# Optimization experiments

Measured on AMD Instinct MI355X. Metric: run time of the kernel, lower is better.

Reference implementation:

```python
import math
import jax, jax.numpy as jnp
from jax import lax

D_MODEL = 1024
BATCH = 8
SEQ = 2048
DEPTH = 1
DEC_BATCH = 128
DEC_SEQ = 1

GM_CHUNK = 128
GM_GROUPS = 4
GM_GROUP_DIM = 128
GM_WIDTH = GM_GROUPS * GM_GROUP_DIM
SSD_HEADS = 16
SSD_HEAD_DIM = 64
SSD_INNER = SSD_HEADS * SSD_HEAD_DIM
SSD_GROUPS = 2
SSD_STATE = 128
SSD_CONV = 4
SSD_CHUNK = 128
SSD_CONV_DIM = SSD_INNER + 2 * SSD_GROUPS * SSD_STATE
MEM_LEN = 256
XA_HEADS = 4
XA_HEAD_DIM = 128
XA_WIDTH = XA_HEADS * XA_HEAD_DIM
N_BRANCH = 3
D_FF = 4 * D_MODEL
EPS = 1e-6
IN_PROJ_DIM = 2 * GM_WIDTH + SSD_INNER + SSD_CONV_DIM + SSD_HEADS + XA_WIDTH + N_BRANCH * D_MODEL


def rmsnorm(x, w):
    xf = x.astype(jnp.float32)
    y = xf * lax.rsqrt(jnp.mean(xf * xf, axis=-1, keepdims=True) + EPS)
    return (y * w.astype(jnp.float32)).astype(x.dtype)


def layernorm(x, w, b):
    xf = x.astype(jnp.float32)
    mu = jnp.mean(xf, axis=-1, keepdims=True)
    xc = xf - mu
    y = xc * lax.rsqrt(jnp.mean(xc * xc, axis=-1, keepdims=True) + EPS)
    return (y * w.astype(jnp.float32) + b.astype(jnp.float32)).astype(x.dtype)


def pad_seq(t, mult):
    n_pad = (-t.shape[1]) % mult
    return jnp.pad(t, [(0, 0), (0, n_pad)] + [(0, 0)] * (t.ndim - 2))


def split_points():
    sizes = (2 * GM_WIDTH, SSD_INNER, SSD_CONV_DIM, SSD_HEADS, XA_WIDTH, N_BRANCH * D_MODEL)
    pts, acc = [], 0
    for s in sizes[:-1]:
        acc += s
        pts.append(acc)
    return pts


def gmlp_mix(uv, ln_w, ln_b, w_s, b_s):
    u, v = jnp.split(uv, 2, axis=-1)
    v = layernorm(v, ln_w, ln_b)
    b, L, _ = v.shape
    vc = pad_seq(v, GM_CHUNK)
    n_c = vc.shape[1] // GM_CHUNK
    vc = vc.reshape(b, n_c, GM_CHUNK, GM_GROUPS, GM_GROUP_DIM)
    causal = jnp.tril(jnp.ones((GM_CHUNK, GM_CHUNK), dtype=bool))
    ws = jnp.where(causal[None], w_s, 0).astype(v.dtype)
    mixed = jnp.einsum('gts,bcsgd->bctgd', ws, vc) + b_s.T.astype(v.dtype)[None, None, :, :, None]
    mixed = mixed.reshape(b, n_c * GM_CHUNK, GM_WIDTH)[:, :L]
    return u * mixed, v


def causal_conv(prev, u, w, bias):
    full = jnp.concatenate([prev.astype(u.dtype), u], axis=1)
    L = u.shape[1]
    out = full[:, 0:L] * w[0]
    for k in range(1, SSD_CONV):
        out = out + full[:, k:k + L] * w[k]
    return out + bias, full[:, L:]


def ssd_chunked(x, dt, A, bm, cm, h0):
    b, L = x.shape[:2]
    E = SSD_HEADS // SSD_GROUPS
    Q = SSD_CHUNK
    x, dt, bm, cm = (pad_seq(t, Q) for t in (x, dt, bm, cm))
    n_c = x.shape[1] // Q
    x = x.reshape(b, n_c, Q, SSD_GROUPS, E, SSD_HEAD_DIM)
    dt = dt.reshape(b, n_c, Q, SSD_GROUPS, E)
    bm = bm.reshape(b, n_c, Q, SSD_GROUPS, SSD_STATE)
    cm = cm.reshape(b, n_c, Q, SSD_GROUPS, SSD_STATE)
    acum = jnp.cumsum(dt * A.reshape(SSD_GROUPS, E), axis=2)
    xdt = x * dt[..., None]
    seg = acum[:, :, :, None] - acum[:, :, None, :]
    causal = jnp.tril(jnp.ones((Q, Q), dtype=bool))[:, :, None, None]
    decay = jnp.exp(jnp.where(causal, seg, -jnp.inf))
    cb = jnp.einsum('bcign,bcjgn->bcijg', cm, bm)
    y_diag = jnp.einsum('bcijg,bcijge,bcjgep->bcigep', cb, decay, xdt)
    decay_end = jnp.exp(acum[:, :, -1:] - acum)
    states = jnp.einsum('bcjgn,bcjge,bcjgep->bcgepn', bm, decay_end, xdt)
    chunk_decay = jnp.exp(acum[:, :, -1])

    def step(h, inp):
        s, d = inp
        return h * d[..., None, None] + s, h

    h_init = h0.reshape(b, SSD_GROUPS, E, SSD_HEAD_DIM, SSD_STATE)
    h_final, h_prev = lax.scan(step, h_init, (jnp.moveaxis(states, 1, 0), jnp.moveaxis(chunk_decay, 1, 0)))
    h_prev = jnp.moveaxis(h_prev, 0, 1)
    y_off = jnp.einsum('bcign,bcgepn,bcige->bcigep', cm, h_prev, jnp.exp(acum))
    y = (y_diag + y_off).reshape(b, n_c * Q, SSD_HEADS, SSD_HEAD_DIM)[:, :L]
    return y, h_final.reshape(b, SSD_HEADS, SSD_HEAD_DIM, SSD_STATE)


def mem_kv(mem, mem_norm_w, w_k, w_v):
    b = mem.shape[0]
    mn = rmsnorm(mem, mem_norm_w)
    k = (mn @ w_k).reshape(b, MEM_LEN, XA_HEADS, XA_HEAD_DIM)
    v = (mn @ w_v).reshape(b, MEM_LEN, XA_HEADS, XA_HEAD_DIM)
    return k, v


def mem_attend(q, k, v):
    s = jnp.einsum('blhd,bmhd->bhlm', q, k).astype(jnp.float32) * (XA_HEAD_DIM ** -0.5)
    p = jax.nn.softmax(s, axis=-1).astype(v.dtype)
    o = jnp.einsum('bhlm,bmhd->blhd', p, v)
    return o.reshape(q.shape[0], q.shape[1], XA_WIDTH)


def decoder_block(h, conv_prev, ssm_prev, mem_k, mem_v,
                  norm_mix_w, w_in, gm_ln_w, gm_ln_b, gm_ws, gm_bs,
                  conv_w, conv_b, dt_bias, a_log, d_skip, ssd_norm_w,
                  w_br_gm, w_br_ssd, w_br_xa, w_out, norm_ffn_w, w_up, w_down):
    b, L, _ = h.shape
    f32 = jnp.float32
    xn = rmsnorm(h, norm_mix_w)
    proj = xn @ w_in
    gm_uv, z, xbc, dt_raw, q, gate_raw = jnp.split(proj, split_points(), axis=-1)
    gm_out, gm_v = gmlp_mix(jax.nn.gelu(gm_uv, approximate=False), gm_ln_w, gm_ln_b, gm_ws, gm_bs)
    xbc, conv_new = causal_conv(conv_prev, xbc, conv_w, conv_b)
    xbc = jax.nn.silu(xbc)
    xs, bm, cm = jnp.split(xbc, [SSD_INNER, SSD_INNER + SSD_GROUPS * SSD_STATE], axis=-1)
    xs_h = xs.reshape(b, L, SSD_HEADS, SSD_HEAD_DIM).astype(f32)
    dt = jax.nn.softplus(dt_raw.astype(f32) + dt_bias.astype(f32))
    A = -jnp.exp(a_log.astype(f32))
    y, ssm_new = ssd_chunked(xs_h, dt, A,
                             bm.reshape(b, L, SSD_GROUPS, SSD_STATE).astype(f32),
                             cm.reshape(b, L, SSD_GROUPS, SSD_STATE).astype(f32),
                             ssm_prev.astype(f32))
    y = y + xs_h * d_skip.astype(f32)[:, None]
    y = y.reshape(b, L, SSD_INNER).astype(h.dtype) * jax.nn.silu(z)
    y = rmsnorm(y.reshape(b, L, SSD_GROUPS, SSD_INNER // SSD_GROUPS),
                ssd_norm_w.reshape(SSD_GROUPS, SSD_INNER // SSD_GROUPS)).reshape(b, L, SSD_INNER)
    xa = mem_attend(q.reshape(b, L, XA_HEADS, XA_HEAD_DIM), mem_k, mem_v)
    gates = jax.nn.sigmoid(gate_raw.astype(f32)).astype(h.dtype).reshape(b, L, N_BRANCH, D_MODEL)
    merged = (gates[:, :, 0] * (gm_out @ w_br_gm)
              + gates[:, :, 1] * (y @ w_br_ssd)
              + gates[:, :, 2] * (xa @ w_br_xa))
    h = h + merged @ w_out
    hn = rmsnorm(h, norm_ffn_w)
    h = h + jnp.square(jax.nn.relu(hn @ w_up)) @ w_down
    return h, conv_new, ssm_new, gm_v


def setup_inputs(seed: int = 0) -> dict:
    key = jax.random.key(seed)
    ks = jax.random.split(key, 40)
    f32 = jnp.float32

    def nrm(k, shape, scale):
        return jax.random.normal(k, shape, f32) * scale

    Ld = DEPTH
    dt0 = jnp.exp(jax.random.uniform(ks[12], (Ld, SSD_HEADS), f32, math.log(1e-3), math.log(1e-1)))
    return {
        "x_prompt": nrm(ks[0], (BATCH, SEQ, D_MODEL), 1.0),
        "x_sample": nrm(ks[1], (DEC_BATCH, DEC_SEQ, D_MODEL), 1.0),
        "mem_prompt": nrm(ks[2], (BATCH, MEM_LEN, D_MODEL), 1.0),
        "cache_mem_k": nrm(ks[3], (Ld, DEC_BATCH, MEM_LEN, XA_HEADS, XA_HEAD_DIM), 1.0),
        "cache_mem_v": nrm(ks[4], (Ld, DEC_BATCH, MEM_LEN, XA_HEADS, XA_HEAD_DIM), 1.0),
        "state_conv": nrm(ks[5], (Ld, DEC_BATCH, SSD_CONV - 1, SSD_CONV_DIM), 1.0),
        "state_ssm": nrm(ks[6], (Ld, DEC_BATCH, SSD_HEADS, SSD_HEAD_DIM, SSD_STATE), 0.1),
        "norm_mix_w": 1.0 + nrm(ks[7], (Ld, D_MODEL), 0.02),
        "w_in": nrm(ks[8], (Ld, D_MODEL, IN_PROJ_DIM), D_MODEL ** -0.5),
        "gm_ln_w": 1.0 + nrm(ks[9], (Ld, GM_WIDTH), 0.02),
        "gm_ln_b": nrm(ks[10], (Ld, GM_WIDTH), 0.02),
        "gm_ws": nrm(ks[11], (Ld, GM_GROUPS, GM_CHUNK, GM_CHUNK), 0.5 * GM_CHUNK ** -0.5),
        "gm_bs": 1.0 + nrm(ks[13], (Ld, GM_GROUPS, GM_CHUNK), 0.02),
        "conv_w": nrm(ks[14], (Ld, SSD_CONV, SSD_CONV_DIM), SSD_CONV ** -0.5),
        "conv_b": nrm(ks[15], (Ld, SSD_CONV_DIM), 0.02),
        "dt_bias": dt0 + jnp.log(-jnp.expm1(-dt0)),
        "a_log": jnp.log(jax.random.uniform(ks[16], (Ld, SSD_HEADS), f32, 1.0, 16.0)),
        "d_skip": 1.0 + nrm(ks[17], (Ld, SSD_HEADS), 0.02),
        "ssd_norm_w": 1.0 + nrm(ks[18], (Ld, SSD_INNER), 0.02),
        "mem_norm_w": 1.0 + nrm(ks[19], (Ld, D_MODEL), 0.02),
        "w_mem_k": nrm(ks[20], (Ld, D_MODEL, XA_WIDTH), D_MODEL ** -0.5),
        "w_mem_v": nrm(ks[21], (Ld, D_MODEL, XA_WIDTH), D_MODEL ** -0.5),
        "w_br_gm": nrm(ks[22], (Ld, GM_WIDTH, D_MODEL), GM_WIDTH ** -0.5),
        "w_br_ssd": nrm(ks[23], (Ld, SSD_INNER, D_MODEL), SSD_INNER ** -0.5),
        "w_br_xa": nrm(ks[24], (Ld, XA_WIDTH, D_MODEL), XA_WIDTH ** -0.5),
        "w_out": nrm(ks[25], (Ld, D_MODEL, D_MODEL), D_MODEL ** -0.5),
        "norm_ffn_w": 1.0 + nrm(ks[26], (Ld, D_MODEL), 0.02),
        "w_up": nrm(ks[27], (Ld, D_MODEL, D_FF), D_MODEL ** -0.5),
        "w_down": nrm(ks[28], (Ld, D_FF, D_MODEL), D_FF ** -0.5),
# ... rest of the reference not shown
```

## Files before the change

### kernel.hip

```cpp
#include <hip/hip_runtime.h>
#include <hip/hip_cooperative_groups.h>
#include <cstdio>
namespace cg = cooperative_groups;

typedef unsigned short u16;
typedef short bf16x8 __attribute__((ext_vector_type(8)));
typedef float f32x4 __attribute__((ext_vector_type(4)));
typedef float f32x2 __attribute__((ext_vector_type(2)));
typedef unsigned u32x2 __attribute__((ext_vector_type(2)));
typedef unsigned u32x4 __attribute__((ext_vector_type(4)));

constexpr int TP = 16384, TS = 128, T = TP + TS;
constexpr float EPS = 1e-6f;
constexpr int NTHREADS = 512;
constexpr int DYN_LDS = 159744;

constexpr size_t OFF_WIN = 0;
constexpr size_t OFF_WKV = OFF_WIN + 14680064;
constexpr size_t OFF_WGM = OFF_WKV + 2097152;
constexpr size_t OFF_WSSD = OFF_WGM + 1048576;
constexpr size_t OFF_WXA = OFF_WSSD + 2097152;
constexpr size_t OFF_WOUT = OFF_WXA + 1048576;
constexpr size_t OFF_WUP = OFF_WOUT + 2097152;
constexpr size_t OFF_WDN = OFF_WUP + 8388608;
// ... 42 lines not shown
__device__ __forceinline__ float silu_f(float x) { return x * __builtin_amdgcn_rcpf(1.f + __builtin_amdgcn_exp2f(-1.4426950409f * x)); }
__device__ __forceinline__ float sigm_f(float x) { return __builtin_amdgcn_rcpf(1.f + __builtin_amdgcn_exp2f(-1.4426950409f * x)); }
__device__ __forceinline__ float gelu_f(float v) {
  const float av = fabsf(v), t = __builtin_amdgcn_rcpf(av * 0.2316418882f + 1.0f);
  float q = t * 0.5307027145f + (-0.7265760135f); q = q * t + 0.7107068705f; q = q * t + (-0.142248368f); q = q * t + 0.127414796f; q = q * t;
  const float e = __builtin_amdgcn_exp2f((v * v) * (-0.72134752044f));
  const float m = v * (q * e), r = v - m;
  return v < 0.f ? m : r;
}
__device__ __forceinline__ float softplus_f(float x) { return fmaxf(x, 0.f) + log1pf(__expf(-fabsf(x))); }
__device__ __forceinline__ int lane_fresh() { int l; asm volatile("v_mbcnt_lo_u32_b32 %0, -1, 0\n\tv_mbcnt_hi_u32_b32 %0, -1, %0" : "=v"(l)); return l; }
__device__ __forceinline__ float shfl_xor_f(float v, int mask) { const int l = lane_fresh(); return __int_as_float(__builtin_amdgcn_ds_bpermute((l ^ mask) << 2, __float_as_int(v))); }
__device__ __forceinline__ float shfl_idx_f(float v, int src) { return __int_as_float(__builtin_amdgcn_ds_bpermute(src << 2, __float_as_int(v))); }
__device__ __forceinline__ float wave_sum(float v) {
#pragma unroll
  for (int o = 32; o >= 1; o >>= 1) v += shfl_xor_f(v, o);
  return v;
}
__device__ __forceinline__ float wave_max(float v) {
#pragma unroll
  for (int o = 32; o >= 1; o >>= 1) v = fmaxf(v, shfl_xor_f(v, o));
  return v;
}
__device__ __forceinline__ f32x4 ld_nt(const float* p) { return __builtin_nontemporal_load((const f32x4*)p); }
__device__ __forceinline__ void st_nt(float* p, f32x4 v) { __builtin_nontemporal_store(v, (f32x4*)p); }
#define MFMA16(a, b, c) __builtin_amdgcn_mfma_f32_16x16x32_bf16((a), (b), (c), 0, 0, 0)


#define XB_TMO      128
#define XB_XCNT(j)  (256  + 64 * (j))
#define XB_XSUB(j)  (1280 + 64 * (j))
#define XB_XGEN(j)  (2304 + 64 * (j))
#define XB_TOP      3328
#define XB_TOPGEN   3392
#define XB_SPIN_CAP (1u << 20)
#define LAS __attribute__((address_space(3)))
__device__ __forceinline__ unsigned xb_ld(unsigned* p) { return __hip_atomic_load(p, __ATOMIC_RELAXED, __HIP_MEMORY_SCOPE_AGENT); }
__device__ __forceinline__ unsigned xb_add(unsigned* p, unsigned v) { return __hip_atomic_fetch_add(p, v, __ATOMIC_RELAXED, __HIP_MEMORY_SCOPE_AGENT); }
__device__ __forceinline__ unsigned xb_xcc_id() { return (unsigned)__builtin_amdgcn_s_getreg((3 << 11) | 20) & 0xFu; }
#define XB_SPIN(cond, bar) do { unsigned _sp = 0; while (cond) { __builtin_amdgcn_s_sleep(1); \
    if ((++_sp & 255u) == 0u) { if (xb_ld(&(bar)[XB_TMO])) break; if (_sp > XB_SPIN_CAP) { atomicAdd(&(bar)[XB_TMO], 1u); break; } } } } while (0)
__shared__ uint4 xb_words;
__device__ __forceinline__ void xcd_barrier_complete(unsigned* bar, unsigned x, unsigned& nloc, unsigned& nx) {
  const unsigned G = gridDim.x;
  unsigned sum, cnt, mine, sp = 0u;
  for (;;) {
    sum = 0u; cnt = 0u; mine = 0u;
#pragma unroll
// ... 160 lines not shown
#pragma unroll
  for (int w = 0; w < 8; ++w) s += *(const f32x4*)(part + ((i * 8 + w) * 64 + lane) * 4);
  return s;
}

struct TJob { const float* src; const float* ks; u16* dst; int ldsrc, col0, k0, K, n0; };
__device__ __forceinline__ TJob tjob_decode(const Params& p, int i) {
  TJob j; char* ws = p.ws; j.ks = nullptr;
  if (i < 1792) { int kt = i & 15, ntl = i >> 4; j.src = p.in[8]; j.ldsrc = 7184; j.K = 1024; j.k0 = kt * 64; j.n0 = ntl * 64; j.col0 = j.n0 + (j.n0 >= 3584 ? 16 : 0); j.dst = (u16*)(ws + OFF_WIN); }
  else if ((i -= 1792) < 128) { int kt = i & 15, ntl = i >> 4; j.src = p.in[20]; j.ldsrc = 512; j.K = 1024; j.k0 = kt * 64; j.col0 = ntl * 64; j.n0 = (ntl >> 1) * 256 + (ntl & 1) * 64; j.dst = (u16*)(ws + OFF_WKV); }
  else if ((i -= 128) < 128) { int kt = i & 15, ntl = i >> 4; j.src = p.in[21]; j.ldsrc = 512; j.K = 1024; j.k0 = kt * 64; j.col0 = ntl * 64; j.n0 = (ntl >> 1) * 256 + 128 + (ntl & 1) * 64; j.dst = (u16*)(ws + OFF_WKV); }
  else if ((i -= 128) < 128) { int kt = i & 7, ntl = i >> 3; j.src = p.in[22]; j.ldsrc = 1024; j.K = 512; j.k0 = kt * 64; j.col0 = ntl * 64; j.n0 = j.col0; j.dst = (u16*)(ws + OFF_WGM); }
  else if ((i -= 128) < 256) { int kt = i & 15, ntl = i >> 4; j.src = p.in[23]; j.ldsrc = 1024; j.K = 1024; j.k0 = kt * 64; j.col0 = ntl * 64; j.n0 = j.col0; j.dst = (u16*)(ws + OFF_WSSD); j.ks = p.in[18]; }
  else if ((i -= 256) < 128) { int kt = i & 7, ntl = i >> 3; j.src = p.in[24]; j.ldsrc = 1024; j.K = 512; j.k0 = kt * 64; j.col0 = ntl * 64; j.n0 = j.col0; j.dst = (u16*)(ws + OFF_WXA); }
  else if ((i -= 128) < 256) { int kt = i & 15, ntl = i >> 4; j.src = p.in[25]; j.ldsrc = 1024; j.K = 1024; j.k0 = kt * 64; j.col0 = ntl * 64; j.n0 = j.col0; j.dst = (u16*)(ws + OFF_WOUT); }
  else if ((i -= 256) < 1024) { int kt = i & 15, ntl = i >> 4; j.src = p.in[27]; j.ldsrc = 4096; j.K = 1024; j.k0 = kt * 64; j.col0 = ntl * 64; j.n0 = j.col0; j.dst = (u16*)(ws + OFF_WUP); j.ks = p.in[26]; }
  else { i -= 1024; int kt = i & 63, ntl = i >> 6; j.src = p.in[28]; j.ldsrc = 1024; j.K = 4096; j.k0 = kt * 64; j.col0 = ntl * 64; j.n0 = j.col0; j.dst = (u16*)(ws + OFF_WDN); }
  return j;
}
__device__ __forceinline__ void ttile_load(const TJob& j, int tid, f32x4 (&v)[2]) {
#pragma unroll
  for (int i = 0; i < 2; ++i) {
    const int kk = (tid >> 4) + 32 * i, nn = (tid & 15) * 4;
    v[i] = ld_nt(j.src + (size_t)(j.k0 + kk) * j.ldsrc + j.col0 + nn);
    if (j.ks) v[i] = v[i] * j.ks[j.k0 + kk];
  }
}
__device__ __forceinline__ void ttile_store(const TJob& j, int tid, const f32x4 (&v)[2]) {
  float* tile = (float*)g_shm;
  __syncthreads();
#pragma unroll
  for (int i = 0; i < 2; ++i) {
    const int kk = (tid >> 4) + 32 * i, nn = (tid & 15) * 4;
    tile[kk * 65 + nn] = v[i][0]; tile[kk * 65 + nn + 1] = v[i][1]; tile[kk * 65 + nn + 2] = v[i][2]; tile[kk * 65 + nn + 3] = v[i][3];
  }
  __syncthreads();
  {
    const int nn = tid >> 3, k8 = (tid & 7) * 8;
    u32x4 w;
    w.x = cvt_pk(tile[(k8 + 0) * 65 + nn], tile[(k8 + 1) * 65 + nn]); w.y = cvt_pk(tile[(k8 + 2) * 65 + nn], tile[(k8 + 3) * 65 + nn]);
    w.z = cvt_pk(tile[(k8 + 4) * 65 + nn], tile[(k8 + 5) * 65 + nn]); w.w = cvt_pk(tile[(k8 + 6) * 65 + nn], tile[(k8 + 7) * 65 + nn]);
    *(u32x4*)(j.dst + (size_t)(j.n0 + nn) * j.K + j.k0 + k8) = w;
  }
}

__device__ __forceinline__ void phaseA(const Params& p, const int wv, const int rep) {
  const int lane = lane_fresh(), wid = wv, tid = wv * 64 + lane;
// ... 52 lines not shown
  }
  u16* WSB = (u16*)(ws + OFF_WSB);
  for (int i = blockIdx.x * NTHREADS + tid; i < 65536; i += gridDim.x * NTHREADS) {
    int s = i & 127, tt = (i >> 7) & 127;
    WSB[i] = f2bf(s <= tt ? p.in[11][i] : 0.f);
  }
  for (int i = blockIdx.x * NTHREADS + tid; i < 128 * 3072; i += gridDim.x * NTHREADS) {
    int b = i / 3072, rem = i - b * 3072;
    p.out[O_CONVS + (size_t)b * 4608 + rem] = p.in[5][(size_t)b * 4608 + 1536 + rem];
  }
}

template <int SEC> __device__ __forceinline__ void epiB(const Params& p, int row, int col, f32x4 v) {
  char* ws = p.ws;
  if (SEC == 0) { f32x4 o = {gelu_f(v[0]), gelu_f(v[1]), gelu_f(v[2]), gelu_f(v[3])}; *(u32x2*)((u16*)(ws + OFF_UV) + (size_t)row * 1024 + col) = pack4(o); }
  else if (SEC == 1) { f32x4 o = {silu_f(v[0]), silu_f(v[1]), silu_f(v[2]), silu_f(v[3])}; *(u32x2*)((u16*)(ws + OFF_ZS) + (size_t)row * 1024 + (col - 1024)) = pack4(o); }
  else if (SEC == 2) {
    int c = col - 2048;
    *(u32x2*)((u16*)(ws + OFF_XBC) + (size_t)row * 1536 + c) = pack4(v);
    if (row >= TP) { *(f32x4*)(p.out + O_CONVS + (size_t)(row - TP) * 4608 + 3072 + c) = v; }
    else { int pos = row & 2047; if (pos >= 2045) *(f32x4*)(p.out + O_CONVP + (size_t)(row >> 11) * 4608 + (pos - 2045) * 1536 + c) = v; }
  }
  else if (SEC == 3) { *(u32x2*)((u16*)((char*)p.out + OOFF_Q) + (size_t)row * 512 + (col - 3584)) = pack4(v); }
  else if (SEC == 4) { f32x4 o = {sigm_f(v[0]), sigm_f(v[1]), sigm_f(v[2]), sigm_f(v[3])}; *(u32x2*)((u16*)(ws + OFF_GATE) + (size_t)row * 3072 + (col - 4096)) = pack4(o); }
  else {
    if (col < 512) {
      st_nt(p.out + O_MEMK + (size_t)row * 512 + col, v);
      *(u32x2*)((u16*)(ws + OFF_KP) + (size_t)row * 512 + col) = pack4(v);
    } else {
      int c = col - 512;
      st_nt(p.out + O_MEMV + (size_t)row * 512 + c, v);
      int b = row >> 8, mm = row & 255, hh = c >> 7, d = c & 127;
      int x = mm & 31, pos = (mm & ~31) + 8 * ((x >> 2) & 3) + 4 * (x >> 4) + (x & 3);
      u16* vt = (u16*)(ws + OFF_VT) + ((size_t)(b * 4 + hh) * 128 + d) * 256 + pos;
      vt[0] = f2bf(v[0]); vt[256] = f2bf(v[1]); vt[512] = f2bf(v[2]); vt[768] = f2bf(v[3]);
    }
  }
}
__device__ __forceinline__ int secB(int col) { return col < 1024 ? 0 : col < 2048 ? 1 : col < 3584 ? 2 : col < 4096 ? 3 : 4; }

__device__ __forceinline__ void phaseB(const Params& p, const int wv, const int rep) {
  const int wid = wv, wr = wid >> 2, wc = wid & 3;
  char* ws = p.ws;
  const u16* XN = (const u16*)((char*)p.out + OOFF_XN);
  {
    const u16* WIN = (const u16*)(ws + OFF_WIN);
    int t_ = blockIdx.x;
    const int tend = 1792 * rep;
    Acc acc;
    if (t_ < tend) {
      const int t = t_ >= 1792 ? t_ - 1792 : t_;
      kloop_t<1, true>(XN + (size_t)((t & 63) * 256) * 1024, 1024, WIN + (size_t)((t >> 6) * 256) * 1024, 1024, 1024, acc, wv);
    }
    while (t_ < tend) {
// ... 62 lines not shown
  u16* h_l = xw_l + 64 * 136;
  float* acum_l = (float*)(h_l + 64 * 136);
  float* dt_l = acum_l + 128;
  const u16* XBC = (const u16*)(ws + OFF_XBC);
  const u16* ZS = (const u16*)(ws + OFF_ZS);
  const float* DT = (const float*)(ws + OFF_DT);
  u16* Y = (u16*)((char*)p.out + OOFF_XN);
  float* YPS = (float*)(ws + OFF_YPS);
  const float Ah = -__expf(p.in[16][h]);
  const float Dh = p.in[17][h];
  const float* convw = p.in[13];
  const float* convb = p.in[14];
  const int cc = tid & 31, rg = tid >> 5;
  const int colbc = (cc < 16) ? (1024 + g * 128 + cc * 8) : (1280 + g * 128 + (cc - 16) * 8);
  const int xc = tid & 7, xr = tid >> 3;
  const int colx = h * 64 + xc * 8;
  const int j0 = rg * 8;
  f32x4 hacc[4];
#pragma unroll
  for (int pb = 0; pb < 4; ++pb) hacc[pb] = (f32x4){0.f, 0.f, 0.f, 0.f};
  u32x4 u[11], ux[5];
  float a0 = 0.f, a1 = 0.f;
#define SSD_PREFETCH(cn) do { const int t0n = b * 2048 + (cn) * 128; \
    _Pragma("unroll") for (int i_ = 0; i_ < 11; ++i_) { const int j_ = j0 - 3 + i_; const bool ok_ = ((cn) > 0) | (j_ >= 0); \
      u[i_] = *(const u32x4*)(XBC + (size_t)(t0n + (ok_ ? j_ : 0)) * 1536 + colbc); const unsigned m_ = ok_ ? 0xffffffffu : 0u; \
      u[i_].x &= m_; u[i_].y &= m_; u[i_].z &= m_; u[i_].w &= m_; } \
    _Pragma("unroll") for (int k_ = 0; k_ < 5; ++k_) { const int j_ = 2 * xr - 3 + k_; const bool ok_ = ((cn) > 0) | (j_ >= 0); \
      ux[k_] = *(const u32x4*)(XBC + (size_t)(t0n + (ok_ ? j_ : 0)) * 1536 + colx); const unsigned m_ = ok_ ? 0xffffffffu : 0u; \
      ux[k_].x &= m_; ux[k_].y &= m_; ux[k_].z &= m_; ux[k_].w &= m_; } \
    if (wid == 0) { a0 = DT[(size_t)(t0n + 2 * lane) * 16 + h]; a1 = DT[(size_t)(t0n + 2 * lane + 1) * 16 + h]; } } while (0)
  SSD_PREFETCH(0);
#pragma unroll 1
  for (int c = 0; c < 16; ++c) {
    const int t0 = b * 2048 + c * 128;
    __syncthreads();
#pragma unroll
    for (int pb = 0; pb < 4; ++pb) *(u32x2*)(h_l + (pb * 16 + fr) * 136 + wid * 16 + fq * 4) = pack4(hacc[pb]);
    if (wid == 0) {
      dt_l[2 * lane] = a0; dt_l[2 * lane + 1] = a1;
      float s = (a0 + a1) * Ah;
#pragma unroll
      for (int o = 1; o < 64; o <<= 1) { float v = shfl_idx_f(s, (lane - o) & 63); if (lane >= o) s += v; }
      acum_l[2 * lane + 1] = s; acum_l[2 * lane] = s - a1 * Ah;
    }
    {
      float w[4][8], bias[8];
#pragma unroll
      for (int k = 0; k < 4; ++k) { f32x4 w0 = *(const f32x4*)(convw + k * 1536 + colbc), w1 = *(const f32x4*)(convw + k * 1536 + colbc + 4);
        w[k][0] = w0[0]; w[k][1] = w0[1]; w[k][2] = w0[2]; w[k][3] = w0[3]; w[k][4] = w1[0]; w[k][5] = w1[1]; w[k][6] = w1[2]; w[k][7] = w1[3]; }
      { f32x4 b0 = *(const f32x4*)(convb + colbc), b1 = *(const f32x4*)(convb + colbc + 4);
        bias[0] = b0[0]; bias[1] = b0[1]; bias[2] = b0[2]; bias[3] = b0[3]; bias[4] = b1[0]; bias[5] = b1[1]; bias[6] = b1[2]; bias[7] = b1[3]; }
      unsigned outp[8][4];
// ... 73 lines not shown
#pragma unroll
    for (int r2 = 0; r2 < 2; ++r2) {
      int pp = (tid >> 4) + 32 * r2, jc = tid & 15;
      u32x4 xv = *(const u32x4*)(xT_l + pp * 136 + jc * 8);
      float wj[8];
#pragma unroll
      for (int e = 0; e < 8; ++e) wj[e] = dt_l[jc * 8 + e] * __expf(alast - acum_l[jc * 8 + e]);
      u32x4 ov;
      ov.x = cvt_pk(bflo(xv.x) * wj[0], bfhi(xv.x) * wj[1]); ov.y = cvt_pk(bflo(xv.y) * wj[2], bfhi(xv.y) * wj[3]);
      ov.z = cvt_pk(bflo(xv.z) * wj[4], bfhi(xv.z) * wj[5]); ov.w = cvt_pk(bflo(xv.w) * wj[6], bfhi(xv.w) * wj[7]);
      *(u32x4*)(xw_l + pp * 136 + jc * 8) = ov;
    }
    __syncthreads();
    {
      const int i = wid * 16 + fr;
      const float ai = acum_l[i];
#pragma unroll
      for (int jb = 0; jb < 8; ++jb) {
        f32x4 gv = {0.f, 0.f, 0.f, 0.f};
        if (jb <= wid) {
          f32x4 aj = *(const f32x4*)(acum_l + jb * 16 + fq * 4);
          f32x4 dj = *(const f32x4*)(dt_l + jb * 16 + fq * 4);
#pragma unroll
          for (int e = 0; e < 4; ++e) { int j = jb * 16 + fq * 4 + e; gv[e] = (j <= i) ? cb[jb][e] * __expf(ai - aj[e]) * dj[e] : 0.f; }
        }
        *(u32x2*)(G_l + i * 136 + jb * 16 + fq * 4) = pack4(gv);
      }
    }
    __syncthreads();
    {
      const int i = wid * 16 + fr, tok = t0 + i;
      const float ea = __expf(acum_l[i]);
      float ss = 0.f;
      bf16x8 gf[4];
#pragma unroll
      for (int ks = 0; ks < 4; ++ks) gf[ks] = *(const bf16x8*)(G_l + (wid * 16 + fr) * 136 + ks * 32 + fq * 8);
#pragma unroll
      for (int pb = 0; pb < 4; ++pb) {
        f32x4 y = {0.f, 0.f, 0.f, 0.f};
#pragma unroll
        for (int ks = 0; ks < 4; ++ks) { bf16x8 hf = *(const bf16x8*)(h_l + (pb * 16 + fr) * 136 + ks * 32 + fq * 8); y = MFMA16(hf, cf[ks], y); }
        y = y * ea;
#pragma unroll
        for (int ks = 0; ks < 4; ++ks) {
          if (ks <= (wid >> 1)) {
            bf16x8 xf = *(const bf16x8*)(xT_l + (pb * 16 + fr) * 136 + ks * 32 + fq * 8);
            y = MFMA16(xf, gf[ks], y);
// ... 7 lines not shown
      }
      ss += shfl_xor_f(ss, 16); ss += shfl_xor_f(ss, 32);
      if (fq == 0) { YPS[(size_t)tok * 32 + g * 16 + (h & 7) * 2] = ss; YPS[(size_t)tok * 32 + g * 16 + (h & 7) * 2 + 1] = 0.f; }
    }
    {
      const float dl = __expf(alast);
      bf16x8 btf[4];
#pragma unroll
      for (int ks = 0; ks < 4; ++ks) btf[ks] = *(const bf16x8*)(BT_l + (wid * 16 + fr) * 136 + ks * 32 + fq * 8);
#pragma unroll
      for (int pb = 0; pb < 4; ++pb) {
        hacc[pb] = hacc[pb] * dl;
#pragma unroll
        for (int ks = 0; ks < 4; ++ks) {
          bf16x8 xwf = *(const bf16x8*)(xw_l + (pb * 16 + fr) * 136 + ks * 32 + fq * 8);
          hacc[pb] = MFMA16(btf[ks], xwf, hacc[pb]);
        }
      }
    }
  }
#undef SSD_PREFETCH
#pragma unroll
  for (int pb = 0; pb < 4; ++pb)
    st_nt(p.out + O_SSMP + ((size_t)(b * 16 + h) * 64 + pb * 16 + fr) * 128 + wid * 16 + fq * 4, hacc[pb]);
}

__device__ __forceinline__ void memkv_tile(const Params& p, int item, const int wv, unsigned* bar) {
  const int wid = wv, wr = wid >> 2, wc = wid & 3;
  const int h = item & 3, b = item >> 2;
  char* ws = p.ws;
  Acc acc; ACC_ZERO(acc);
  kloop((const u16*)(ws + OFF_MN) + (size_t)(b * 256) * 1024, 1024, (const u16*)(ws + OFF_WKV) + (size_t)(h * 256) * 1024, 1024, 1024, acc, wv);
  ACC_FOREACH({
    const int row = b * 256 + rrow;
    const int col = (rcol < 128) ? (h * 128 + rcol) : (512 + h * 128 + rcol - 128);
    epiB<5>(p, row, col, v);
  });
  asm volatile("s_waitcnt vmcnt(0)" ::: "memory");
  __syncthreads();
  if (wv == 0) { if (lane_fresh() == 0) { __builtin_amdgcn_fence(__ATOMIC_RELEASE, "agent"); asm volatile("s_waitcnt vmcnt(0)" ::: "memory"); (void)xb_add(&bar[6144 + item * 16], 1u); } }
}

__device__ __forceinline__ void attn_prompt_item(const Params& p, int item, const int wv, unsigned* bar) {
  const int lane = lane_fresh(), wid = wv, tid = wv * 64 + lane, fr = lane & 15, fq = lane >> 4;
  const int qt = item & 7, h = (item >> 3) & 3, b = item >> 5;
  char* ws = p.ws;
  u16* K_l = (u16*)g_shm;
// ... 25 lines not shown
#pragma unroll
  for (int mb = 0; mb < 16; ++mb) {
    s[mb][0] = (f32x4){0.f, 0.f, 0.f, 0.f}; s[mb][1] = (f32x4){0.f, 0.f, 0.f, 0.f};
#pragma unroll
    for (int ks = 0; ks < 4; ++ks) {
      bf16x8 kf = *(const bf16x8*)(K_l + (mb * 16 + fr) * 136 + ks * 32 + fq * 8);
      s[mb][0] = MFMA16(kf, qf[0][ks], s[mb][0]);
      s[mb][1] = MFMA16(kf, qf[1][ks], s[mb][1]);
    }
  }
  const float cexp = 0.08838834764831845f * 1.4426950408889634f;
  float inv[2];
  bf16x8 pf[2][8];
#pragma unroll
  for (int qb = 0; qb < 2; ++qb) {
    float mx = -1e30f;
#pragma unroll
    for (int mb = 0; mb < 16; ++mb) mx = fmaxf(mx, fmaxf(fmaxf(s[mb][qb][0], s[mb][qb][1]), fmaxf(s[mb][qb][2], s[mb][qb][3])));
    mx = fmaxf(mx, shfl_xor_f(mx, 16)); mx = fmaxf(mx, shfl_xor_f(mx, 32));
    float sum = 0.f;
#pragma unroll
    for (int mb = 0; mb < 16; ++mb)
#pragma unroll
      for (int e = 0; e < 4; ++e) { float pv = exp2f((s[mb][qb][e] - mx) * cexp); s[mb][qb][e] = pv; sum += pv; }
    sum += shfl_xor_f(sum, 16); sum += shfl_xor_f(sum, 32);
    inv[qb] = 1.f / sum;
#pragma unroll
    for (int st = 0; st < 8; ++st) {
      u32x2 lo = pack4(s[2 * st][qb]), hi = pack4(s[2 * st + 1][qb]);
      u32x4 w = {lo.x, lo.y, hi.x, hi.y};
      pf[qb][st] = __builtin_bit_cast(bf16x8, w);
    }
  }
  f32x4 o[8][2];
#pragma unroll
  for (int db = 0; db < 8; ++db) { o[db][0] = (f32x4){0.f, 0.f, 0.f, 0.f}; o[db][1] = (f32x4){0.f, 0.f, 0.f, 0.f}; }
#pragma unroll
  for (int st = 0; st < 8; ++st)
#pragma unroll
    for (int db = 0; db < 8; ++db) {
      bf16x8 vf = *(const bf16x8*)(VT_l + (db * 16 + fr) * 264 + st * 32 + fq * 8);
      o[db][0] = MFMA16(vf, pf[0][st], o[db][0]);
      o[db][1] = MFMA16(vf, pf[1][st], o[db][1]);
    }
#pragma unroll
  for (int qb = 0; qb < 2; ++qb)
#pragma unroll
// ... 99 lines not shown
  u16* Y = (u16*)((char*)p.out + OOFF_XN);
  float* YPS = (float*)(ws + OFF_YPS);
  const float* sc = p.in[5] + (size_t)b * 4608;
  const float* convw = p.in[13];
  const float* convb = p.in[14];
  auto conv1 = [&](int col) -> float {
    float o = convb[col] + convw[col] * sc[col] + convw[1536 + col] * sc[1536 + col] + convw[3072 + col] * sc[3072 + col]
            + convw[4608 + col] * bf2f(XBC[(size_t)tok * 1536 + col]);
    return silu_f(o);
  };
  const float x = conv1(h * 64 + lane);
  const int n4 = (lane & 31) * 4, hf = lane >> 5;
  float Bv[4], Cv[4];
#pragma unroll
  for (int e = 0; e < 4; ++e) { Bv[e] = conv1(1024 + g * 128 + n4 + e); Cv[e] = conv1(1280 + g * 128 + n4 + e); }
  const float dt = DT[(size_t)tok * 16 + h];
  const float dA = __expf(-dt * __expf(p.in[16][h]));
  const float* st = p.in[6] + ((size_t)(b * 16 + h) * 64) * 128;
  float* so = p.out + O_SSMS + ((size_t)(b * 16 + h) * 64) * 128;
  float ymine = 0.f;
#pragma unroll 8
  for (int r = 0; r < 32; ++r) {
    const int pp = 2 * r + hf;
    f32x4 hv = ld_nt(st + (size_t)pp * 128 + n4);
    const float xp = shfl_idx_f(x, pp) * dt;
    f32x4 hn;
    float yp = 0.f;
#pragma unroll
    for (int e = 0; e < 4; ++e) { hn[e] = dA * hv[e] + xp * Bv[e]; yp += hn[e] * Cv[e]; }
    st_nt(so + (size_t)pp * 128 + n4, hn);
#pragma unroll
    for (int o = 16; o >= 1; o >>= 1) yp += shfl_xor_f(yp, o);
    if ((lane & 31) == r) ymine = yp;
  }
  const int pm = 2 * (lane & 31) + hf;
  const float xm = shfl_idx_f(x, pm);
  const float zs = bf2f(ZS[(size_t)tok * 1024 + h * 64 + pm]);
  const float yg = (ymine + xm * p.in[17][h]) * zs;
  float ss = wave_sum(yg * yg);
  Y[(size_t)tok * 1024 + h * 64 + pm] = f2bf(yg);
  if (lane == 0) { YPS[(size_t)tok * 32 + g * 16 + (h & 7) * 2] = ss; YPS[(size_t)tok * 32 + g * 16 + (h & 7) * 2 + 1] = 0.f; }
}

__device__ __forceinline__ void attn_sample_item(const Params& p, int item, const int wv) {
  const int lane = lane_fresh(), wid = wv, tid = wv * 64 + lane;
  const int h = item & 3, b = item >> 2, tok = TP + b;
  float* sc_l = (float*)g_shm;
  float* red_l = sc_l + 256;
  u16* Q = (u16*)((char*)p.out + OOFF_Q);
  const float* Kc = p.in[3] + ((size_t)b * 256 * 4 + h) * 128;
  const float* Vc = p.in[4] + ((size_t)b * 256 * 4 + h) * 128;
  const int vdch = tid & 31, vmg = tid >> 5;
  f32x4 vreg[16];
#pragma unroll
  for (int i = 0; i < 16; ++i) vreg[i] = ld_nt(Vc + (size_t)(vmg * 16 + i) * 512 + vdch * 4);
  __syncthreads();
  {
    const int dch = lane & 15, ksub = lane >> 4;
    u32x4 qw = *(const u32x4*)(Q + (size_t)tok * 512 + h * 128 + dch * 8);
    float q[8] = {bflo(qw.x), bfhi(qw.x), bflo(qw.y), bfhi(qw.y), bflo(qw.z), bfhi(qw.z), bflo(qw.w), bfhi(qw.w)};
#pragma unroll
    for (int it = 0; it < 8; ++it) {
      const int mm = wid * 32 + it * 4 + ksub;
      f32x4 k0 = ld_nt(Kc + (size_t)mm * 512 + dch * 8), k1 = ld_nt(Kc + (size_t)mm * 512 + dch * 8 + 4);
      float d = q[0] * k0[0] + q[1] * k0[1] + q[2] * k0[2] + q[3] * k0[3] + q[4] * k1[0] + q[5] * k1[1] + q[6] * k1[2] + q[7] * k1[3];
      d += shfl_xor_f(d, 1); d += shfl_xor_f(d, 2); d += shfl_xor_f(d, 4); d += shfl_xor_f(d, 8);
      if (dch == 0) sc_l[mm] = d * 0.08838834764831845f;
    }
  }
  __syncthreads();
  float pv[4];
  {
    float mx = -1e30f;
#pragma unroll
    for (int i = 0; i < 4; ++i) { pv[i] = sc_l[lane + 64 * i]; mx = fmaxf(mx, pv[i]); }
    mx = wave_max(mx);
    float sum = 0.f;
#pragma unroll
    for (int i = 0; i < 4; ++i) { pv[i] = __expf(pv[i] - mx); sum += pv[i]; }
    sum = wave_sum(sum);
    const float inv = 1.f / sum;
#pragma unroll
    for (int i = 0; i < 4; ++i) pv[i] *= inv;
  }
  __syncthreads();
  if (wid == 0) {
#pragma unroll
// ... 77 lines not shown
      const int lane_e = lane_fresh(), fr = lane_e & 15, fq = lane_e >> 4;
      const int r0 = brow + wr * 64 + fr, c0 = bcol + wc * 32 + fq * 4;
      u32x2 gq[2][4], dq[2][4];
#define D_LOAD(g, buf) do { const int row_ = r0 + ((g) >> 2) * 128 + ((g) & 3) * 16; \
        _Pragma("unroll") for (int q = 0; q < 4; ++q) { const int col_ = c0 + (q >> 1) * 128 + (q & 1) * 16; \
          gq[buf][q] = (u32x2){0x3f803f80u, 0x3f803f80u}; dq[buf][q] = (u32x2){0x3f803f80u, 0x3f803f80u}; \
          if (br != 1) gq[buf][q] = *(const u32x2*)(GATE + (size_t)row_ * 3072 + gnum + col_); \
          if (br == 0 || br == 2) dq[buf][q] = *(const u32x2*)(GATE + (size_t)row_ * 3072 + gden + col_); } } while (0)
      D_LOAD(0, 0);
      if (br < 3) { const u16 *An, *Bn; int ldn; opnd(br + 1, An, Bn, ldn); kloop_t<1, false>(An, ldn, Bn, ldn, 512, acc, wv); }
#pragma unroll
      for (int g = 0; g < 8; ++g) {
        if (g < 7) D_LOAD(g + 1, (g + 1) & 1);
        __builtin_amdgcn_sched_barrier(0);
        const int ai = g >> 2, m = g & 3, rrow = ai * 128 + wr * 64 + m * 16 + fr, row_ = brow + rrow;
        const float rs0 = rs_l[rrow * 2], rs1 = rs_l[rrow * 2 + 1];
        const float rsc = (br == 0) ? __builtin_amdgcn_rcpf(rs0) : (br == 1) ? rs0 * __builtin_amdgcn_rcpf(rs1) : (br == 2) ? rs1 : 1.f;
#pragma unroll
        for (int q = 0; q < 4; ++q) {
          const int col_ = c0 + (q >> 1) * 128 + (q & 1) * 16;
          const f32x4 gn = unpack4(gq[g & 1][q]), gd = unpack4(dq[g & 1][q]);
          f32x4 sc;
#pragma unroll
          for (int e = 0; e < 4; ++e) sc[e] = gn[e] * rsc * __builtin_amdgcn_rcpf(fmaxf(gd[e], 1e-30f));
          f32x4 o = acc[ai][q >> 1][m][q & 1] * sc;
          acc[ai][q >> 1][m][q & 1] = o;
          if (br == 3) *(u32x2*)(MERGED + (size_t)row_ * 1024 + col_) = pack4(o);
        }
        __builtin_amdgcn_sched_barrier(0);
      }
#undef D_LOAD
    }
  }
  for (int gb = blockIdx.x; gb < 256; gb += gridDim.x) {
    const int task0 = gb * 2, mt = task0 >> 6, nt0 = task0 & 63, r0 = TP + mt * 16;
    skgemm<8>([&](int i) { const int br = i & 3; return br == 0 ? GM + (size_t)r0 * 512 : br == 1 ? Y + (size_t)r0 * 1024 : br == 2 ? Y + (size_t)r0 * 1024 + 512 : XA + (size_t)r0 * 512; },
              [&](int i) { const int br = i & 3, c0 = (nt0 + (i >> 2)) * 16; return br == 0 ? WGM + (size_t)c0 * 512 : br == 1 ? WSSD + (size_t)c0 * 1024 : br == 2 ? WSSD + (size_t)c0 * 1024 + 512 : WXA + (size_t)c0 * 512; },
              [&](int i) { const int br = i & 3; return (br == 1 || br == 2) ? 1024 : 512; }, 64, wv);
    if (wv < 2) {
      const int lane_e = lane_fresh(), fr = lane_e & 15, fq = lane_e >> 4;
      const int row = r0 + fr, col = (nt0 + wv) * 16 + fq * 4;
      const u16* gp_ = GATE + (size_t)row * 3072 + col;
      f32x4 g0 = unpack4(*(const u32x2*)gp_), g1 = unpack4(*(const u32x2*)(gp_ + 1024)), g2 = unpack4(*(const u32x2*)(gp_ + 2048));
      float rs[2];
#pragma unroll
      for (int gg = 0; gg < 2; ++gg) {
        const float* ps = YPS + (size_t)row * 32 + gg * 16;
        f32x4 a = *(const f32x4*)ps + *(const f32x4*)(ps + 4) + *(const f32x4*)(ps + 8) + *(const f32x4*)(ps + 12);
        rs[gg] = rsqrtf((a[0] + a[1] + a[2] + a[3]) * (1.f / 512.f) + EPS);
      }
      f32x4 a0 = skreduce(wv * 4 + 0), a1 = skreduce(wv * 4 + 1), a2 = skreduce(wv * 4 + 2), a3 = skreduce(wv * 4 + 3);
      f32x4 o = g0 * a0 + g1 * (a1 * rs[0] + a2 * rs[1]) + g2 * a3;
      *(u32x2*)(MERGED + (size_t)row * 1024 + col) = pack4(o);
    }
  }
}

__device__ __forceinline__ void phaseE(const Params& p, const int wv, const int rep) {
  const int wid = wv, wr = wid >> 2, wc = wid & 3;
  char* ws = p.ws;
  const u16* MERGED = (const u16*)(ws + OFF_MERGED);
  const u16* WOUT = (const u16*)(ws + OFF_WOUT);
  u16* H2B = (u16*)(ws + OFF_H2B);
  float* PS = (float*)(ws + OFF_PS);
  float* PSS = (float*)(ws + OFF_PSS);
  for (int t_ = blockIdx.x; t_ < 256 * rep; t_ += gridDim.x) {
// ... 155 lines not shown
        const int tid = wv * 64 + lane_fresh();
        if (tid < 256) {
          f32x4 r4 = *(const f32x4*)(red + tid * 4);
          __hip_atomic_store(XS + (size_t)(brow + tid) * 4 + pn, r4[0] + r4[1] + r4[2] + r4[3], __ATOMIC_RELAXED, __HIP_MEMORY_SCOPE_AGENT);
        }
        asm volatile("s_waitcnt vmcnt(0)" ::: "memory");
        __syncthreads();
        if (tid == 0) {
          (void)xb_add(&CNT[pm * 16], 1u);
          XB_SPIN(xb_ld(&CNT[pm * 16]) < 4u, bar);
        }
        __syncthreads();
        if (tid < 256) {
          float sq = 0.f;
#pragma unroll
          for (int q = 0; q < 4; ++q) sq += __hip_atomic_load(XS + (size_t)(brow + tid) * 4 + q, __ATOMIC_RELAXED, __HIP_MEMORY_SCOPE_AGENT);
          rstd_l[tid] = rsqrtf(sq * (1.f / 1024.f) + EPS);
        }
        __syncthreads();
      }
      ACC_FOREACH({
        const float rs = rstd_l[rrow];
        const f32x4 wv4 = *(const f32x4*)(wfin + bcol + rcol);
        st_nt(p.out + O_Y + (size_t)(brow + rrow) * 1024 + bcol + rcol, v * rs * wv4);
      });
    }
  }
  for (int gb = blockIdx.x; gb < 256; gb += gridDim.x) {
    const int task0 = gb * 2, mt = task0 >> 6, nt0 = task0 & 63;
    const u16* Ab = ACT + (size_t)(TP + mt * 16) * 4096;
    skgemm<2>([&](int) { return Ab; }, [&](int i) { return WDN + (size_t)((nt0 + i) * 16) * 4096; }, [&](int) { return 4096; }, 512, wv);
    if (!fused) {
      if (wv < 2) {
        const int lane_e = lane_fresh(), fr = lane_e & 15, fq = lane_e >> 4;
        const int row = TP + mt * 16 + fr, col = (nt0 + wv) * 16 + fq * 4;
        const size_t o = (size_t)row * 1024 + col;
        *(f32x4*)(p.out + O_Y + o) = skreduce(wv) + unpack4(*(const u32x2*)(H2 + o));
      }
    } else {
      unsigned* last_l = (unsigned*)g_shm + 8192;
      if (wv < 2) {
        const int lane_e = lane_fresh(), fr = lane_e & 15, fq = lane_e >> 4;
        const int row = TP + mt * 16 + fr, col = (nt0 + wv) * 16 + fq * 4;
        const size_t o = (size_t)row * 1024 + col;
        f32x4 v = skreduce(wv) + unpack4(*(const u32x2*)(H2 + o));
        float* yo = p.out + O_Y + o;
#pragma unroll
// ... 101 lines not shown
```

Baseline: 1.034 ms.

## Drop nontemporal accesses, store gate reciprocals, trim SSD masking, use fast exp2

Replaces every nontemporal load and store with ordinary vector accesses. The gate epilogue now stores 1+exp(-x) instead of the sigmoid, and consumers take reciprocals, so the division moves to where gates are used. The SSD conv prefetch skips boundary masking for chunks after the first, and the causal mask in the G build runs only on diagonal blocks. Cross-attention softmax switches to the hardware exp2. Together these reduce per-element ALU work and change cache behaviour; the gate encoding shift slightly alters rounding in bf16.

```diff
diff --git a/kernel.hip b/kernel.hip
--- a/kernel.hip
+++ b/kernel.hip
@@ -88,8 +88,6 @@
   for (int o = 32; o >= 1; o >>= 1) v = fmaxf(v, shfl_xor_f(v, o));
   return v;
 }
-__device__ __forceinline__ f32x4 ld_nt(const float* p) { return __builtin_nontemporal_load((const f32x4*)p); }
-__device__ __forceinline__ void st_nt(float* p, f32x4 v) { __builtin_nontemporal_store(v, (f32x4*)p); }
 #define MFMA16(a, b, c) __builtin_amdgcn_mfma_f32_16x16x32_bf16((a), (b), (c), 0, 0, 0)
 
 
@@ -296,7 +294,7 @@
 #pragma unroll
   for (int i = 0; i < 2; ++i) {
     const int kk = (tid >> 4) + 32 * i, nn = (tid & 15) * 4;
-    v[i] = ld_nt(j.src + (size_t)(j.k0 + kk) * j.ldsrc + j.col0 + nn);
+    v[i] = *(const f32x4*)(j.src + (size_t)(j.k0 + kk) * j.ldsrc + j.col0 + nn);
     if (j.ks) v[i] = v[i] * j.ks[j.k0 + kk];
   }
 }
@@ -395,14 +393,16 @@
     else { int pos = row & 2047; if (pos >= 2045) *(f32x4*)(p.out + O_CONVP + (size_t)(row >> 11) * 4608 + (pos - 2045) * 1536 + c) = v; }
   }
   else if (SEC == 3) { *(u32x2*)((u16*)((char*)p.out + OOFF_Q) + (size_t)row * 512 + (col - 3584)) = pack4(v); }
-  else if (SEC == 4) { f32x4 o = {sigm_f(v[0]), sigm_f(v[1]), sigm_f(v[2]), sigm_f(v[3])}; *(u32x2*)((u16*)(ws + OFF_GATE) + (size_t)row * 3072 + (col - 4096)) = pack4(o); }
+  else if (SEC == 4) { f32x4 o;
+#pragma unroll
+    for (int e = 0; e < 4; ++e) o[e] = 1.f + __builtin_amdgcn_exp2f(fminf(-1.4426950409f * v[e], 100.f)); *(u32x2*)((u16*)(ws + OFF_GATE) + (size_t)row * 3072 + (col - 4096)) = pack4(o); }
   else {
     if (col < 512) {
-      st_nt(p.out + O_MEMK + (size_t)row * 512 + col, v);
+      *(f32x4*)(p.out + O_MEMK + (size_t)row * 512 + col) = v;
       *(u32x2*)((u16*)(ws + OFF_KP) + (size_t)row * 512 + col) = pack4(v);
     } else {
       int c = col - 512;
-      st_nt(p.out + O_MEMV + (size_t)row * 512 + c, v);
+      *(f32x4*)(p.out + O_MEMV + (size_t)row * 512 + c) = v;
       int b = row >> 8, mm = row & 255, hh = c >> 7, d = c & 127;
       int x = mm & 31, pos = (mm & ~31) + 8 * ((x >> 2) & 3) + 4 * (x >> 4) + (x & 3);
       u16* vt = (u16*)(ws + OFF_VT) + ((size_t)(b * 4 + hh) * 128 + d) * 256 + pos;
@@ -511,12 +511,17 @@
   u32x4 u[11], ux[5];
   float a0 = 0.f, a1 = 0.f;
 #define SSD_PREFETCH(cn) do { const int t0n = b * 2048 + (cn) * 128; \
-    _Pragma("unroll") for (int i_ = 0; i_ < 11; ++i_) { const int j_ = j0 - 3 + i_; const bool ok_ = ((cn) > 0) | (j_ >= 0); \
-      u[i_] = *(const u32x4*)(XBC + (size_t)(t0n + (ok_ ? j_ : 0)) * 1536 + colbc); const unsigned m_ = ok_ ? 0xffffffffu : 0u; \
-      u[i_].x &= m_; u[i_].y &= m_; u[i_].z &= m_; u[i_].w &= m_; } \
-    _Pragma("unroll") for (int k_ = 0; k_ < 5; ++k_) { const int j_ = 2 * xr - 3 + k_; const bool ok_ = ((cn) > 0) | (j_ >= 0); \
-      ux[k_] = *(const u32x4*)(XBC + (size_t)(t0n + (ok_ ? j_ : 0)) * 1536 + colx); const unsigned m_ = ok_ ? 0xffffffffu : 0u; \
-      ux[k_].x &= m_; ux[k_].y &= m_; ux[k_].z &= m_; ux[k_].w &= m_; } \
+    if ((cn) > 0) { \
+      _Pragma("unroll") for (int i_ = 0; i_ < 11; ++i_) u[i_] = *(const u32x4*)(XBC + (size_t)(t0n + j0 - 3 + i_) * 1536 + colbc); \
+      _Pragma("unroll") for (int k_ = 0; k_ < 5; ++k_) ux[k_] = *(const u32x4*)(XBC + (size_t)(t0n + 2 * xr - 3 + k_) * 1536 + colx); \
+    } else { \
+      _Pragma("unroll") for (int i_ = 0; i_ < 11; ++i_) { const int j_ = j0 - 3 + i_; const bool ok_ = j_ >= 0; \
+        u[i_] = *(const u32x4*)(XBC + (size_t)(t0n + (ok_ ? j_ : 0)) * 1536 + colbc); const unsigned m_ = ok_ ? 0xffffffffu : 0u; \
+        u[i_].x &= m_; u[i_].y &= m_; u[i_].z &= m_; u[i_].w &= m_; } \
+      _Pragma("unroll") for (int k_ = 0; k_ < 5; ++k_) { const int j_ = 2 * xr - 3 + k_; const bool ok_ = j_ >= 0; \
+        ux[k_] = *(const u32x4*)(XBC + (size_t)(t0n + (ok_ ? j_ : 0)) * 1536 + colx); const unsigned m_ = ok_ ? 0xffffffffu : 0u; \
+        ux[k_].x &= m_; ux[k_].y &= m_; ux[k_].z &= m_; ux[k_].w &= m_; } \
+    } \
     if (wid == 0) { a0 = DT[(size_t)(t0n + 2 * lane) * 16 + h]; a1 = DT[(size_t)(t0n + 2 * lane + 1) * 16 + h]; } } while (0)
   SSD_PREFETCH(0);
 #pragma unroll 1
@@ -636,7 +641,11 @@
           f32x4 aj = *(const f32x4*)(acum_l + jb * 16 + fq * 4);
           f32x4 dj = *(const f32x4*)(dt_l + jb * 16 + fq * 4);
 #pragma unroll
-          for (int e = 0; e < 4; ++e) { int j = jb * 16 + fq * 4 + e; gv[e] = (j <= i) ? cb[jb][e] * __expf(ai - aj[e]) * dj[e] : 0.f; }
+          for (int e = 0; e < 4; ++e) gv[e] = cb[jb][e] * __expf(ai - aj[e]) * dj[e];
+          if (jb == wid) {
+#pragma unroll
+            for (int e = 0; e < 4; ++e) gv[e] = (fq * 4 + e <= fr) ? gv[e] : 0.f;
+          }
         }
         *(u32x2*)(G_l + i * 136 + jb * 16 + fq * 4) = pack4(gv);
       }
@@ -690,7 +699,7 @@
 #undef SSD_PREFETCH
 #pragma unroll
   for (int pb = 0; pb < 4; ++pb)
-    st_nt(p.out + O_SSMP + ((size_t)(b * 16 + h) * 64 + pb * 16 + fr) * 128 + wid * 16 + fq * 4, hacc[pb]);
+    *(f32x4*)(p.out + O_SSMP + ((size_t)(b * 16 + h) * 64 + pb * 16 + fr) * 128 + wid * 16 + fq * 4) = hacc[pb];
 }
 
 __device__ __forceinline__ void memkv_tile(const Params& p, int item, const int wv, unsigned* bar) {
@@ -762,7 +771,7 @@
 #pragma unroll
     for (int mb = 0; mb < 16; ++mb)
 #pragma unroll
-      for (int e = 0; e < 4; ++e) { float pv = exp2f((s[mb][qb][e] - mx) * cexp); s[mb][qb][e] = pv; sum += pv; }
+      for (int e = 0; e < 4; ++e) { float pv = __builtin_amdgcn_exp2f((s[mb][qb][e] - mx) * cexp); s[mb][qb][e] = pv; sum += pv; }
     sum += shfl_xor_f(sum, 16); sum += shfl_xor_f(sum, 32);
     inv[qb] = 1.f / sum;
 #pragma unroll
@@ -908,13 +917,13 @@
 #pragma unroll 8
   for (int r = 0; r < 32; ++r) {
     const int pp = 2 * r + hf;
-    f32x4 hv = ld_nt(st + (size_t)pp * 128 + n4);
+    f32x4 hv = *(const f32x4*)(st + (size_t)pp * 128 + n4);
     const float xp = shfl_idx_f(x, pp) * dt;
     f32x4 hn;
     float yp = 0.f;
 #pragma unroll
     for (int e = 0; e < 4; ++e) { hn[e] = dA * hv[e] + xp * Bv[e]; yp += hn[e] * Cv[e]; }
-    st_nt(so + (size_t)pp * 128 + n4, hn);
+    *(f32x4*)(so + (size_t)pp * 128 + n4) = hn;
 #pragma unroll
     for (int o = 16; o >= 1; o >>= 1) yp += shfl_xor_f(yp, o);
     if ((lane & 31) == r) ymine = yp;
@@ -939,7 +948,7 @@
   const int vdch = tid & 31, vmg = tid >> 5;
   f32x4 vreg[16];
 #pragma unroll
-  for (int i = 0; i < 16; ++i) vreg[i] = ld_nt(Vc + (size_t)(vmg * 16 + i) * 512 + vdch * 4);
+  for (int i = 0; i < 16; ++i) vreg[i] = *(const f32x4*)(Vc + (size_t)(vmg * 16 + i) * 512 + vdch * 4);
   __syncthreads();
   {
     const int dch = lane & 15, ksub = lane >> 4;
@@ -948,7 +957,7 @@
 #pragma unroll
     for (int it = 0; it < 8; ++it) {
       const int mm = wid * 32 + it * 4 + ksub;
-      f32x4 k0 = ld_nt(Kc + (size_t)mm * 512 + dch * 8), k1 = ld_nt(Kc + (size_t)mm * 512 + dch * 8 + 4);
+      f32x4 k0 = *(const f32x4*)(Kc + (size_t)mm * 512 + dch * 8), k1 = *(const f32x4*)(Kc + (size_t)mm * 512 + dch * 8 + 4);
       float d = q[0] * k0[0] + q[1] * k0[1] + q[2] * k0[2] + q[3] * k0[3] + q[4] * k1[0] + q[5] * k1[1] + q[6] * k1[2] + q[7] * k1[3];
       d += shfl_xor_f(d, 1); d += shfl_xor_f(d, 2); d += shfl_xor_f(d, 4); d += shfl_xor_f(d, 8);
       if (dch == 0) sc_l[mm] = d * 0.08838834764831845f;
@@ -1072,7 +1081,7 @@
           const f32x4 gn = unpack4(gq[g & 1][q]), gd = unpack4(dq[g & 1][q]);
           f32x4 sc;
 #pragma unroll
-          for (int e = 0; e < 4; ++e) sc[e] = gn[e] * rsc * __builtin_amdgcn_rcpf(fmaxf(gd[e], 1e-30f));
+          for (int e = 0; e < 4; ++e) sc[e] = gd[e] * rsc * __builtin_amdgcn_rcpf(gn[e]);
           f32x4 o = acc[ai][q >> 1][m][q & 1] * sc;
           acc[ai][q >> 1][m][q & 1] = o;
           if (br == 3) *(u32x2*)(MERGED + (size_t)row_ * 1024 + col_) = pack4(o);
@@ -1092,6 +1101,8 @@
       const int row = r0 + fr, col = (nt0 + wv) * 16 + fq * 4;
       const u16* gp_ = GATE + (size_t)row * 3072 + col;
       f32x4 g0 = unpack4(*(const u32x2*)gp_), g1 = unpack4(*(const u32x2*)(gp_ + 1024)), g2 = unpack4(*(const u32x2*)(gp_ + 2048));
+#pragma unroll
+      for (int e = 0; e < 4; ++e) { g0[e] = __builtin_amdgcn_rcpf(g0[e]); g1[e] = __builtin_amdgcn_rcpf(g1[e]); g2[e] = __builtin_amdgcn_rcpf(g2[e]); }
       float rs[2];
 #pragma unroll
       for (int gg = 0; gg < 2; ++gg) {
@@ -1293,7 +1304,7 @@
       ACC_FOREACH({
         const float rs = rstd_l[rrow];
         const f32x4 wv4 = *(const f32x4*)(wfin + bcol + rcol);
-        st_nt(p.out + O_Y + (size_t)(brow + rrow) * 1024 + bcol + rcol, v * rs * wv4);
+        *(f32x4*)(p.out + O_Y + (size_t)(brow + rrow) * 1024 + bcol + rcol) = v * rs * wv4;
       });
     }
   }
```

Result: no change. 1.030 ms (-0.4%).
